# Kernel optimization log

Measured on AMD Instinct MI355X. Metric: run time of the kernel, lower is better.

The kernel has to match this reference:

```python
"""Hybrid autoregressive decoder trunk, 4 layers.

Even layers: one combined q/k/v projection whose heads are split into two groups.
  - group A (8 heads): stick-breaking attention (no softmax, no positions, strictly causal).
  - group B (8 heads): causal dilated sliding-window attention (LongNet-style mixture of
    (window, dilation) = (128,1), (512,4), (2048,16)); partial rotary (first quarter of head
    dims, theta=500000); the three patterns are merged per position by their softmax
    denominators. Keys are gathered by stride (residue-class split) and attended in banded blocks.
  Head outputs are concatenated and sent through one output projection.
Odd layers: forgetting attention (FoX), 16 heads, data-dependent forget gates from the same
  combined projection; no other positional encoding.
Every layer: pre-RMSNorm mixer + residual, pre-RMSNorm SwiGLU FFN + residual. Final RMSNorm.

Input  x: (BATCH, SEQ, D_MODEL) float32.
Output  : (BATCH, SEQ, D_MODEL).
"""
import jax, jax.numpy as jnp
from jax import lax

D_MODEL = 1024
BATCH = 8
SEQ = 2048
DEPTH = 4

HEAD_DIM = 64
N_HEADS = D_MODEL // HEAD_DIM
N_SB_HEADS = N_HEADS // 2
N_FOX_HEADS = N_HEADS
D_ATTN = N_HEADS * HEAD_DIM
D_FF = -(-8 * D_MODEL // (3 * 256)) * 256
ROPE_THETA = 500000.0
ROT_DIM = HEAD_DIM // 4
Q_BLOCK = 128
DIL_PATTERNS = ((128, 1), (512, 4), (2048, 16))
RMS_EPS = 1e-5
N_EVEN = (DEPTH + 1) // 2
N_ODD = DEPTH // 2


def rms_norm(x, g):
    xf = x.astype(jnp.float32)
    y = xf * lax.rsqrt(jnp.mean(xf * xf, axis=-1, keepdims=True) + RMS_EPS)
    return (y * g.astype(jnp.float32)).astype(x.dtype)


def partial_rotary(x, pos):
    half = ROT_DIM // 2
    inv_freq = ROPE_THETA ** (-jnp.arange(half, dtype=jnp.float32) * 2.0 / ROT_DIM)
    ang = pos[:, None] * inv_freq[None, :]
    cos = jnp.cos(ang)[:, None, :].astype(x.dtype)
    sin = jnp.sin(ang)[:, None, :].astype(x.dtype)
    x1, x2, x_pass = x[..., :half], x[..., half:ROT_DIM], x[..., ROT_DIM:]
    return jnp.concatenate([x1 * cos - x2 * sin, x2 * cos + x1 * sin, x_pass], axis=-1)


def stick_breaking_attention(q, k, v):
    B, H, S, Dh = q.shape
    nb = S // Q_BLOCK
    qb = q.reshape(B, H, nb, Q_BLOCK, Dh).transpose(2, 0, 1, 3, 4)
    kpos = jnp.arange(S)

    def block(args):
        qblk, n = args
        z = jnp.einsum('bhqd,bhkd->bhqk', qblk, k).astype(jnp.float32)
        qpos = n * Q_BLOCK + jnp.arange(Q_BLOCK)
        strict = kpos[None, :] < qpos[:, None]
        log_1m_beta = jnp.where(strict, jax.nn.log_sigmoid(-z), 0.0)
        between = lax.cumsum(log_1m_beta, axis=3, reverse=True) - log_1m_beta
        a = jnp.where(strict, jnp.exp(jax.nn.log_sigmoid(z) + between), 0.0)
        return jnp.einsum('bhqk,bhkd->bhqd', a.astype(v.dtype), v)

    out = lax.map(block, (qb, jnp.arange(nb)))
    return out.transpose(1, 2, 0, 3, 4).reshape(B, H, S, Dh)


def dilated_window_attention(q, k, v, window, dilation):
    B, S, H, Dh = q.shape
    span = window // dilation
    L = S // dilation
    nb = -(-L // span)
    Lp = nb * span

    def to_blocks(t):
        t = t.reshape(B, L, dilation, H, Dh)
        t = jnp.pad(t, ((0, 0), (0, Lp - L), (0, 0), (0, 0), (0, 0)))
        return t.reshape(B, nb, span, dilation, H, Dh)

    def with_prev(t):
        prev = jnp.pad(t[:, :-1], ((0, 0), (1, 0), (0, 0), (0, 0), (0, 0), (0, 0)))
        return jnp.concatenate([prev, t], axis=2)

    qb = to_blocks(q)
    kw = with_prev(to_blocks(k))
    vw = with_prev(to_blocks(v))
    s = jnp.einsum('bnqrhd,bnkrhd->bnrhqk', qb, kw).astype(jnp.float32)
    a = jnp.arange(span)[None, :, None]
    kk = jnp.arange(2 * span)[None, None, :]
    blk = jnp.arange(nb)[:, None, None]
    valid = (kk >= a) & (kk <= a + span) & (blk * span - span + kk >= 0)
    s = jnp.where(valid[None, :, None, None], s, -jnp.inf)
    m = jnp.max(s, axis=-1, keepdims=True)
    p = jnp.exp(s - m)
    l = jnp.sum(p, axis=-1, keepdims=True)
    o = jnp.einsum('bnrhqk,bnkrhd->bnqrhd', (p / l).astype(v.dtype), vw)
    lse = (m + jnp.log(l))[..., 0]
    o = o.reshape(B, Lp, dilation, H, Dh)[:, :L].reshape(B, S, H, Dh)
    lse = lse.transpose(0, 1, 4, 2, 3).reshape(B, Lp, dilation, H)[:, :L].reshape(B, S, H)
    return o, lse


def forgetting_attention(q, k, v, log_f):
    B, H, S, Dh = q.shape
    F = lax.cumsum(log_f, axis=2)
    nb = S // Q_BLOCK
    qb = q.reshape(B, H, nb, Q_BLOCK, Dh).transpose(2, 0, 1, 3, 4)
    Fb = F.reshape(B, H, nb, Q_BLOCK).transpose(2, 0, 1, 3)
    kpos = jnp.arange(S)

    def block(args):
        qblk, Fq, n = args
        z = jnp.einsum('bhqd,bhkd->bhqk', qblk, k).astype(jnp.float32)
        z = z + Fq[..., None] - F[:, :, None, :]
        qpos = n * Q_BLOCK + jnp.arange(Q_BLOCK)
        z = jnp.where(kpos[None, :] <= qpos[:, None], z, -jnp.inf)
        p = jax.nn.softmax(z, axis=-1)
        return jnp.einsum('bhqk,bhkd->bhqd', p.astype(v.dtype), v)

    out = lax.map(block, (qb, Fb, jnp.arange(nb)))
    return out.transpose(1, 2, 0, 3, 4).reshape(B, H, S, Dh)


def even_mixer(h, w_qkv, w_o):
    B, S, _ = h.shape
    scale = HEAD_DIM ** -0.5
    qkv = (h @ w_qkv).reshape(B, S, 3, N_HEADS, HEAD_DIM)
    q, k, v = qkv[:, :, 0], qkv[:, :, 1], qkv[:, :, 2]
    qa = (q[:, :, :N_SB_HEADS] * scale).transpose(0, 2, 1, 3)
    ka = k[:, :, :N_SB_HEADS].transpose(0, 2, 1, 3)
    va = v[:, :, :N_SB_HEADS].transpose(0, 2, 1, 3)
    out_a = stick_breaking_attention(qa, ka, va).transpose(0, 2, 1, 3)
    pos = jnp.arange(S, dtype=jnp.float32)
    qd = partial_rotary(q[:, :, N_SB_HEADS:], pos) * scale
    kd = partial_rotary(k[:, :, N_SB_HEADS:], pos)
    vd = v[:, :, N_SB_HEADS:]
    outs, lses = [], []
    for window, dilation in DIL_PATTERNS:
        o_p, lse_p = dilated_window_attention(qd, kd, vd, window, dilation)
        outs.append(o_p)
        lses.append(lse_p)
    mix = jax.nn.softmax(jnp.stack(lses), axis=0)
    out_b = jnp.einsum('pbsh,pbshd->bshd', mix.astype(vd.dtype), jnp.stack(outs))
    o = jnp.concatenate([out_a, out_b], axis=2).reshape(B, S, D_ATTN)
    return o @ w_o


def odd_mixer(h, w_qkvf, b_forget, w_o):
    B, S, _ = h.shape
    scale = HEAD_DIM ** -0.5
    proj = h @ w_qkvf
    qkv = proj[..., :3 * D_ATTN].reshape(B, S, 3, N_FOX_HEADS, HEAD_DIM)
    f_logit = proj[..., 3 * D_ATTN:] + b_forget
    log_f = jax.nn.log_sigmoid(f_logit.astype(jnp.float32)).transpose(0, 2, 1)
    q = (qkv[:, :, 0] * scale).transpose(0, 2, 1, 3)
    k = qkv[:, :, 1].transpose(0, 2, 1, 3)
    v = qkv[:, :, 2].transpose(0, 2, 1, 3)
    o = forgetting_attention(q, k, v, log_f).transpose(0, 2, 1, 3).reshape(B, S, D_ATTN)
    return o @ w_o


def swiglu(h, w_in, w_out):
    g, u = jnp.split(h @ w_in, 2, axis=-1)
    return (jax.nn.silu(g) * u) @ w_out


def setup_inputs(seed: int = 0) -> dict:
    key = jax.random.key(seed)
    ks = jax.random.split(key, 12)
    f32 = jnp.float32
    res_scale = (2.0 * DEPTH) ** -0.5
    x = jax.random.normal(ks[0], (BATCH, SEQ, D_MODEL), f32)
    norm_mix = 1.0 + 0.02 * jax.random.normal(ks[1], (DEPTH, D_MODEL), f32)
    w_qkv_even = jax.random.normal(ks[2], (N_EVEN, D_MODEL, 3 * D_ATTN), f32) * D_MODEL ** -0.5
    w_o_even = jax.random.normal(ks[3], (N_EVEN, D_ATTN, D_MODEL), f32) * (D_ATTN ** -0.5 * res_scale)
    w_qkvf_odd = jax.random.normal(ks[4], (N_ODD, D_MODEL, 3 * D_ATTN + N_FOX_HEADS), f32) * D_MODEL ** -0.5
    b_forget = jax.random.uniform(ks[5], (N_ODD, N_FOX_HEADS), f32, minval=1.0, maxval=4.0)
    w_o_odd = jax.random.normal(ks[6], (N_ODD, D_ATTN, D_MODEL), f32) * (D_ATTN ** -0.5 * res_scale)
    norm_ffn = 1.0 + 0.02 * jax.random.normal(ks[7], (DEPTH, D_MODEL), f32)
    w_ffn_in = jax.random.normal(ks[8], (DEPTH, D_MODEL, 2 * D_FF), f32) * D_MODEL ** -0.5
    w_ffn_out = jax.random.normal(ks[9], (DEPTH, D_FF, D_MODEL), f32) * (D_FF ** -0.5 * res_scale)
    norm_final = 1.0 + 0.02 * jax.random.normal(ks[10], (D_MODEL,), f32)
    return {"x": x, "norm_mix": norm_mix, "w_qkv_even": w_qkv_even, "w_o_even": w_o_even,
            "w_qkvf_odd": w_qkvf_odd, "b_forget": b_forget, "w_o_odd": w_o_odd,
            "norm_ffn": norm_ffn, "w_ffn_in": w_ffn_in, "w_ffn_out": w_ffn_out,
            "norm_final": norm_final}


def reference(x, norm_mix, w_qkv_even, w_o_even, w_qkvf_odd, b_forget, w_o_odd,
              norm_ffn, w_ffn_in, w_ffn_out, norm_final):
    for layer in range(DEPTH):
        h = rms_norm(x, norm_mix[layer])
        if layer % 2 == 0:
            x = x + even_mixer(h, w_qkv_even[layer // 2], w_o_even[layer // 2])
        else:
            x = x + odd_mixer(h, w_qkvf_odd[layer // 2], b_forget[layer // 2], w_o_odd[layer // 2])
        h = rms_norm(x, norm_ffn[layer])
        x = x + swiglu(h, w_ffn_in[layer], w_ffn_out[layer])
    return rms_norm(x, norm_final)
```

## Files before the change

kernel.hip:

```cpp
#include <hip/hip_runtime.h>
#include <hip/hip_cooperative_groups.h>
#include <cstdio>
#include <cstdint>
namespace cg = cooperative_groups;
namespace pg8 {
#define PG8_LAS __attribute__((address_space(3)))
typedef unsigned short bf16_t;
typedef short bf16x8 __attribute__((ext_vector_type(8)));
typedef float f32x4 __attribute__((ext_vector_type(4)));
typedef unsigned u32x4 __attribute__((ext_vector_type(4)));
constexpr int BM = 256, BK = 64, HALF = 128, HTB = HALF * BK * 2  , STAGE_BYTES = 8 * HTB, NXCD = 8, WGM = 8;

__host__ __device__ __forceinline__ int lds_byte(int r, int c) { const int st = (r >> 4) * 2 + (c >> 5), rr = r & 15, cc = c & 31, ob = rr * 64 + cc * 2; return st * 1024 + (ob ^ (((ob >> 9) & 1) << 5)); }
__host__ __device__ __forceinline__ void stage_rc(int b, int& R, int& C) { const int st = b / 1024, sb = b % 1024, swz = sb ^ (((sb >> 9) & 1) << 5); R = (st >> 1) * 16 + swz / 64; C = (st & 1) * 32 + (swz % 64) / 2; }
__host__ __device__ __forceinline__ int perm32(int rho) { const int n = rho >> 4, i = rho & 15; return 8 * (i >> 2) + 4 * n + (i & 3); }

struct Unit { int pm, pn; };
struct Gemm { const bf16_t* A; const bf16_t* Bt; int M, N, K; };

struct StaticOrder {
    int nM, nN, nwg, G, c;
    __host__ __device__ void init(int M, int N, int G_, int c_) { nM = M / BM; nN = N / BM; nwg = nM * nN; G = G_; c = c_; }
    __host__ __device__ bool next(int i, Unit& u) const {
        const long L = (long)i * G + c; if (L >= nwg) return false;
        int wgid = (int)L; { const int q = nwg / NXCD, r = nwg % NXCD, xcd = wgid % NXCD, off = wgid / NXCD; wgid = (xcd < r ? xcd * (q + 1) : r * (q + 1) + (xcd - r) * q) + off; }
        const int nig = WGM * nN, gid = wgid / nig, fm = gid * WGM, gsz = (nM - fm) < WGM ? (nM - fm) : WGM;
        u.pm = fm + ((wgid % nig) % gsz); u.pn = (wgid % nig) / gsz; return true;
    }
    __device__ __forceinline__ void a_ready(const Unit&) const {}
    __device__ __forceinline__ void done(const Unit&) const {}
};

__device__ __forceinline__ unsigned cvt_pk_bf16(float lo, float hi) { unsigned r; asm volatile("v_cvt_pk_bf16_f32 %0, %1, %2" : "=v"(r) : "v"(lo), "v"(hi)); return r; }
constexpr float RMS_EPS_F = 1e-5f;
__device__ __forceinline__ float rstd_of(const float* rowss, int row) { return 1.0f / sqrtf(rowss[row] * (1.0f / 1024.0f) + RMS_EPS_F); }

struct EpiQKV {
    static constexpr bool PERM = true, AFTER_DRAIN = false;
    bf16_t* O; const float* rowss; const float* rot; int rope;
    __device__ __forceinline__ void operator()(const f32x4 (&acc)[2][2][4][2], const Unit& u, int wr, int wc, int fr, int fq) const {
        const int row0 = u.pm * BM + wr * 64 + fr;
        const int col0 = u.pn * BM + wc * 32 + 8 * fq;
        const bool rt = rope && ((u.pn & 2) != 0) && (u.pn < 8) && ((wc & 1) == 0);
#pragma unroll
        for (int ai = 0; ai < 2; ++ai)
#pragma unroll
            for (int m = 0; m < 4; ++m) {
                const int row = row0 + ai * HALF + m * 16;
                const float rs = rstd_of(rowss, row);
                bf16_t* rowp = O + (size_t)row * 3072 + col0;
                f32x4 c0 = {1.f, 1.f, 1.f, 1.f}, c1 = c0, s0 = {0.f, 0.f, 0.f, 0.f}, s1 = s0;
                if (rt) { const f32x4* rp = (const f32x4*)(rot + (size_t)(row & 2047) * 16); c0 = rp[0]; c1 = rp[1]; s0 = rp[2]; s1 = rp[3]; }
#pragma unroll
                for (int bj = 0; bj < 2; ++bj) {
                    f32x4 v0 = acc[ai][bj][m][0] * rs, v1 = acc[ai][bj][m][1] * rs;
                    if (rt) {
                        f32x4 p0, p1;
#pragma unroll
                        for (int e = 0; e < 4; ++e) { p0[e] = __shfl_xor(v0[e], 16); p1[e] = __shfl_xor(v1[e], 16); }
                        if (fq == 0) { v0 = v0 * c0 - p0 * s0; v1 = v1 * c1 - p1 * s1; }
                        else if (fq == 1) { v0 = v0 * c0 + p0 * s0; v1 = v1 * c1 + p1 * s1; }
                    }
                    u32x4 w; w.x = cvt_pk_bf16(v0[0], v0[1]); w.y = cvt_pk_bf16(v0[2], v0[3]); w.z = cvt_pk_bf16(v1[0], v1[1]); w.w = cvt_pk_bf16(v1[2], v1[3]);
                    *(u32x4*)(rowp + bj * HALF) = w;
                }
            }
    }
};

struct EpiResid {
    static constexpr bool PERM = true, AFTER_DRAIN = false;
    const float* xin; float* xout; bf16_t* xb; float* rowss_next;
    __device__ __forceinline__ void operator()(const f32x4 (&acc)[2][2][4][2], const Unit& u, int wr, int wc, int fr, int fq) const {
        const int row0 = u.pm * BM + wr * 64 + fr;
        const int col0 = u.pn * BM + wc * 32 + 8 * fq;
#pragma unroll
        for (int ai = 0; ai < 2; ++ai)
#pragma unroll
            for (int m = 0; m < 4; ++m) {
                const int row = row0 + ai * HALF + m * 16;
                float ss = 0.f;
#pragma unroll
                for (int bj = 0; bj < 2; ++bj) {
                    const size_t off = (size_t)row * 1024 + col0 + bj * HALF;
                    const f32x4* xi = (const f32x4*)(xin + off);
                    const f32x4 a0 = xi[0] + acc[ai][bj][m][0], a1 = xi[1] + acc[ai][bj][m][1];
                    f32x4* xo = (f32x4*)(xout + off); xo[0] = a0; xo[1] = a1;
                    ss += (a0[0] * a0[0] + a0[1] * a0[1]) + (a0[2] * a0[2] + a0[3] * a0[3]) + (a1[0] * a1[0] + a1[1] * a1[1]) + (a1[2] * a1[2] + a1[3] * a1[3]);
                    u32x4 w; w.x = cvt_pk_bf16(a0[0], a0[1]); w.y = cvt_pk_bf16(a0[2], a0[3]); w.z = cvt_pk_bf16(a1[0], a1[1]); w.w = cvt_pk_bf16(a1[2], a1[3]);
                    *(u32x4*)(xb + off) = w;
                }
                ss += __shfl_xor(ss, 16); ss += __shfl_xor(ss, 32);
                if (fq == 0) atomicAdd(rowss_next + row, ss);
            }
    }
};

struct EpiSwiGLU {
    static constexpr bool PERM = true, AFTER_DRAIN = false;
    bf16_t* H; const float* rowss;
    __device__ __forceinline__ void operator()(const f32x4 (&acc)[2][2][4][2], const Unit& u, int wr, int wc, int fr, int fq) const {
        const int row0 = u.pm * BM + wr * 64 + fr;
        const int col0 = u.pn * HALF + wc * 32 + 8 * fq;
#pragma unroll
        for (int ai = 0; ai < 2; ++ai)
#pragma unroll
            for (int m = 0; m < 4; ++m) {
                const int row = row0 + ai * HALF + m * 16;
                const float rs = rstd_of(rowss, row);
                float h[8];
#pragma unroll
                for (int n = 0; n < 2; ++n)
#pragma unroll
                    for (int e = 0; e < 4; ++e) {
                        const float g = acc[ai][0][m][n][e] * rs, up = acc[ai][1][m][n][e] * rs;
                        const float sg = g * __builtin_amdgcn_rcpf(1.0f + __builtin_amdgcn_exp2f(-1.4426950408889634f * g));
                        h[n * 4 + e] = sg * up;
                    }
                u32x4 w; w.x = cvt_pk_bf16(h[0], h[1]); w.y = cvt_pk_bf16(h[2], h[3]); w.z = cvt_pk_bf16(h[4], h[5]); w.w = cvt_pk_bf16(h[6], h[7]);
                *(u32x4*)(H + (size_t)row * 2816 + col0) = w;
            }
    }
};

struct EpiFinal {
    static constexpr bool PERM = true, AFTER_DRAIN = false;
    const float* xin; float* out; float* rowss_next; const float* gfin; unsigned* cnt;
    __device__ __forceinline__ void operator()(f32x4 (&acc)[2][2][4][2], const Unit& u, int wr, int wc, int fr, int fq) const {
        const int row0 = u.pm * BM + wr * 64 + fr;
        const int col0 = u.pn * BM + wc * 32 + 8 * fq;
#pragma unroll
        for (int ai = 0; ai < 2; ++ai)
#pragma unroll
            for (int m = 0; m < 4; ++m) {
                const int row = row0 + ai * HALF + m * 16;
                float ss = 0.f;
#pragma unroll
                for (int bj = 0; bj < 2; ++bj) {
                    const f32x4* xi = (const f32x4*)(xin + (size_t)row * 1024 + col0 + bj * HALF);
                    const f32x4 a0 = xi[0] + acc[ai][bj][m][0], a1 = xi[1] + acc[ai][bj][m][1];
                    acc[ai][bj][m][0] = a0; acc[ai][bj][m][1] = a1;
                    ss += (a0[0] * a0[0] + a0[1] * a0[1]) + (a0[2] * a0[2] + a0[3] * a0[3]) + (a1[0] * a1[0] + a1[1] * a1[1]) + (a1[2] * a1[2] + a1[3] * a1[3]);
                }
                ss += __shfl_xor(ss, 16); ss += __shfl_xor(ss, 32);
                if (fq == 0) atomicAdd(rowss_next + row, ss);
            }
        asm volatile("s_waitcnt vmcnt(0)" ::: "memory");
        unsigned* c = cnt + 64 * u.pm;
        if ((threadIdx.x & 63) == 0) __hip_atomic_fetch_add(c, 1u, __ATOMIC_RELAXED, __HIP_MEMORY_SCOPE_AGENT);
        { unsigned sp = 0;
          while ((unsigned)__builtin_amdgcn_readfirstlane((int)__hip_atomic_load(c, __ATOMIC_RELAXED, __HIP_MEMORY_SCOPE_AGENT)) < 32u) { __builtin_amdgcn_s_sleep(1); if (++sp > (1u << 22)) break; } }
        __builtin_amdgcn_fence(__ATOMIC_ACQUIRE, "agent");
        f32x4 g0[2], g1[2];
#pragma unroll
        for (int bj = 0; bj < 2; ++bj) { const f32x4* gp = (const f32x4*)(gfin + col0 + bj * HALF); g0[bj] = gp[0]; g1[bj] = gp[1]; }
#pragma unroll
        for (int ai = 0; ai < 2; ++ai)
#pragma unroll
            for (int m = 0; m < 4; ++m) {
                const int row = row0 + ai * HALF + m * 16;
                const float tot = __hip_atomic_load(rowss_next + row, __ATOMIC_RELAXED, __HIP_MEMORY_SCOPE_AGENT);
                const float rs = 1.0f / sqrtf(tot * (1.0f / 1024.0f) + RMS_EPS_F);
#pragma unroll
                for (int bj = 0; bj < 2; ++bj) {
                    f32x4* o = (f32x4*)(out + (size_t)row * 1024 + col0 + bj * HALF);
                    o[0] = acc[ai][bj][m][0] * rs * g0[bj]; o[1] = acc[ai][bj][m][1] * rs * g1[bj];
                }
            }
    }
};

template <class Epi, class Sched, bool ALIGN_EPI = false, bool SP2 = false>
__device__ __forceinline__ void gemm_phase(PG8_LAS unsigned char* lds, const Gemm g, const Sched& S, const Epi& E) {
    int tid_ = threadIdx.x; asm volatile("" : "+v"(tid_));
    const int tid = tid_, wid = __builtin_amdgcn_readfirstlane(tid >> 6), lane = tid & 63, wr = wid >> 2, wc = wid & 3, fr = lane & 15, fq = lane >> 4;
    const int K = g.K, nt = K / BK;
    unsigned voffA[2], voffB[2];
#pragma unroll
    for (int i = 0; i < 2; ++i) { int R, C; stage_rc(tid * 16 + i * 8192, R, C); const int Rb = Epi::PERM ? ((R & ~31) + perm32(R & 31)) : R;
        voffA[i] = (unsigned)(R * K + C) * 2u; voffB[i] = (unsigned)(Rb * K + C) * 2u; }
    const size_t kstep = (size_t)(BK * 2);
    const size_t hstep = (size_t)HALF * K * 2;
    const size_t tstep = 2 * hstep;
    const unsigned ldsw = (unsigned)wid * 1024u;
    const int aoff = lds_byte(wr * 64 + fr, fq * 8), boff = lds_byte(wc * 32 + fr, fq * 8);
#define PG8_SA(b, h) (((b) * 2 + (h)) * HTB)
#define PG8_SB(b, h) ((4 + (b) * 2 + (h)) * HTB)
#define PG8_STAGE(bufoff, gbase, voff) do { _Pragma("unroll") for (int _i = 0; _i < 2; ++_i) \
        __builtin_amdgcn_global_load_lds((const unsigned*)((const char*)(gbase) + (voff)[_i]), (PG8_LAS unsigned*)(lds + (bufoff) + ldsw + _i * 8192), 16, 0, 0); } while (0)
#define PG8_LDA(dst, b, h) do { _Pragma("unroll") for (int m = 0; m < 4; ++m) _Pragma("unroll") for (int k = 0; k < 2; ++k) dst[m][k] = *(const PG8_LAS bf16x8*)(lds + PG8_SA(b, h) + aoff + m * 2048 + k * 1024); } while (0)
#define PG8_LDB(dst, b, h) do { _Pragma("unroll") for (int n = 0; n < 2; ++n) _Pragma("unroll") for (int k = 0; k < 2; ++k) dst[n][k] = *(const PG8_LAS bf16x8*)(lds + PG8_SB(b, h) + boff + n * 2048 + k * 1024); } while (0)
// ... 333 lines not shown
typedef unsigned u32x4 __attribute__((ext_vector_type(4)));
typedef unsigned u32x2 __attribute__((ext_vector_type(2)));

constexpr int NB = 8, SEQ = 2048, DM = 1024, MTOK = NB * SEQ, DFF = 2816, NLAYER = 4, QKV_LD = 3072;
constexpr int NWAVES = 8, NTHR = 512;
constexpr float LOG2E = 1.4426950408889634f;
constexpr int LDS_BYTES = 147456;
constexpr int VROW = 192;
constexpr int VTILE = 32 * VROW;
constexpr int LDS_F = 49152;
constexpr int NPHASE = 2 + 5 * NLAYER;
constexpr int LDS_MISC = 131072;

constexpr size_t MiB = 1u << 20;
constexpr size_t SZ_WQKV = (size_t)3072 * 1024 * 2, SZ_WO = (size_t)1024 * 1024 * 2, SZ_WI = (size_t)5632 * 1024 * 2, SZ_WOUT = (size_t)1024 * 2816 * 2;
constexpr size_t SZ_WLAYER = SZ_WQKV + SZ_WO + SZ_WI + SZ_WOUT;
constexpr size_t WS_W = 0;
constexpr size_t WS_XB = 104 * MiB;
constexpr size_t WS_XRES = WS_XB + 32 * MiB;
constexpr size_t WS_QKV = WS_XRES + 64 * MiB;
constexpr size_t WS_ATT = WS_QKV + 96 * MiB;
constexpr size_t WS_SMALL = WS_ATT + 32 * MiB;
constexpr size_t WS_ROWSS = WS_SMALL;
constexpr size_t WS_ROT = WS_ROWSS + (size_t)9 * MTOK * 4;
constexpr size_t WS_WF = WS_ROT + (size_t)2048 * 16 * 4;
constexpr size_t WS_LOCF = WS_WF + (size_t)2 * 16 * 1024 * 4;
constexpr size_t WS_TOTF = WS_LOCF + (size_t)128 * 2048 * 4;
constexpr size_t WS_LSE = WS_TOTF + (size_t)128 * 32 * 4;
constexpr size_t WS_BAR = WS_LSE + (size_t)2 * MTOK * 8 * 4;
constexpr size_t WS_PCNT = WS_BAR + 16384;
constexpr size_t WS_END = WS_PCNT + 16384;
static_assert(SZ_WLAYER * 4 <= 104 * MiB, "weights fit");

struct Args {
    const float* x; const float* norm_mix; const float* w_qkv_even; const float* w_o_even; const float* w_qkvf_odd; const float* b_forget; const float* w_o_odd;
    const float* norm_ffn; const float* w_ffn_in; const float* w_ffn_out; const float* norm_final;
    float* out; unsigned char* ws; int ph_lo, ph_hi;
};

__device__ __forceinline__ unsigned f2bf(float f) { unsigned u = __builtin_bit_cast(unsigned, f); return (u + 0x7fffu + ((u >> 16) & 1u)) >> 16; }
__device__ __forceinline__ unsigned pk2(float lo, float hi) { return f2bf(lo) | (f2bf(hi) << 16); }
__device__ __forceinline__ unsigned cvtpk(float lo, float hi) { unsigned r; asm volatile("v_cvt_pk_bf16_f32 %0, %1, %2" : "=v"(r) : "v"(lo), "v"(hi)); return r; }
__device__ __forceinline__ float wave_sum(float v) {
#pragma unroll
    for (int o = 1; o < 64; o <<= 1) v += __shfl_xor(v, o);
    return v;
}
#define LDS_WAIT() asm volatile("s_waitcnt lgkmcnt(0)" ::: "memory")
__device__ __forceinline__ int otid() { int t = threadIdx.x; asm volatile("" : "+v"(t)); return t; }

#ifndef FUSE_FINAL
#define FUSE_FINAL 1
#endif
#ifndef CONV_SPLIT
#define CONV_SPLIT 1
#endif
__device__ __forceinline__ void transpose_item(const float* W, int ldw, int K, int k0, int src_col, bf16_t* WT, int dst_row, const float* gain, float cscale, LAS float* scr, int lane) {
    const int kr = lane >> 3, c4 = lane & 7;
    f32x4 v[8]; float g[8];
#pragma unroll
    for (int i = 0; i < 8; ++i) { const int kk = 8 * i + kr; v[i] = *(const f32x4*)(W + (size_t)(k0 + kk) * ldw + src_col + 4 * c4); g[i] = gain ? gain[k0 + kk] * cscale : cscale; }
#pragma unroll
    for (int i = 0; i < 8; ++i) { const int kk = 8 * i + kr; LAS float* d = scr + kk * 33 + 4 * c4; d[0] = v[i].x * g[i]; d[1] = v[i].y * g[i]; d[2] = v[i].z * g[i]; d[3] = v[i].w * g[i]; }
    LDS_WAIT(); asm volatile("" ::: "memory");
    const int c = lane & 7;
#pragma unroll
    for (int j = 0; j < 4; ++j) { const int n = (lane >> 3) + 8 * j; const LAS float* s = scr + (8 * c) * 33 + n;
        u32x4 o; o.x = pk2(s[0 * 33], s[1 * 33]); o.y = pk2(s[2 * 33], s[3 * 33]); o.z = pk2(s[4 * 33], s[5 * 33]); o.w = pk2(s[6 * 33], s[7 * 33]);
        *(u32x4*)(WT + (size_t)(dst_row + n) * K + k0 + 8 * c) = o; }
    LDS_WAIT(); asm volatile("" ::: "memory");
}

__device__ __forceinline__ void convert_weights(const Args& a, int l_lo, int l_hi, LAS unsigned char* lds, int gw, int NGW) {
// ... 21 lines not shown
            transpose_item(a.w_ffn_in + (size_t)l * 1024 * 5632, 5632, 1024, 64 * kb, bj * 2816 + 128 * pn + c0, (bf16_t*)((unsigned char*)wl + SZ_WQKV + SZ_WO), n0, a.norm_ffn + l * 1024, 1.0f, scr, lane);
            continue; }
        r -= I_IN;
        {
            const int kb = r / 32, nb = r % 32, n0 = 32 * nb;
            transpose_item(a.w_ffn_out + (size_t)l * 2816 * 1024, 1024, 2816, 64 * kb, n0, (bf16_t*)((unsigned char*)wl + SZ_WQKV + SZ_WO + SZ_WI), n0, nullptr, 1.0f, scr, lane);
        }
    }
}

__device__ __forceinline__ void prologue(const Args& a, LAS unsigned char* lds, int vwg, int G) {
    const int tid = otid(), lane = tid & 63, wave = __builtin_amdgcn_readfirstlane(tid >> 6);
    const int gw = vwg * NWAVES + wave, NGW = G * NWAVES;
    convert_weights(a, 0, (CONV_SPLIT && G == 256) ? 1 : NLAYER, lds, gw, NGW);
    bf16_t* xb = (bf16_t*)(a.ws + WS_XB); float* rowss = (float*)(a.ws + WS_ROWSS);
    for (int m = gw; m < MTOK; m += NGW) {
        const f32x4* xr = (const f32x4*)(a.x + (size_t)m * DM) + lane; float s = 0.f; f32x4 v[4];
#pragma unroll
        for (int j = 0; j < 4; ++j) { v[j] = xr[64 * j]; s += (v[j].x * v[j].x + v[j].y * v[j].y) + (v[j].z * v[j].z + v[j].w * v[j].w); }
        s = wave_sum(s);
        unsigned long long* o8 = (unsigned long long*)(xb + (size_t)m * DM) + lane;
#pragma unroll
        for (int j = 0; j < 4; ++j) o8[64 * j] = (unsigned long long)pk2(v[j].x, v[j].y) | ((unsigned long long)pk2(v[j].z, v[j].w) << 32);
        if (lane == 0) rowss[m] = s;
    }
    const int gt = vwg * NTHR + tid, NGT = G * NTHR;
    for (int i = gt; i < 8 * MTOK; i += NGT) rowss[MTOK + i] = 0.f;
    float* rot = (float*)(a.ws + WS_ROT);
    for (int i = gt; i < 2048 * 8; i += NGT) {
        const int pos = i >> 3, j = i & 7;
        const float invf[8] = {1.0f, 0.19392274474868576f, 0.03760603093086393f, 0.007292664737217109f, 0.001414213562373095f, 0.0002742481756762073f, 5.318295896944988e-05f, 1.031338537721246e-05f};
        float fq = invf[0];
#pragma unroll
        for (int t = 1; t < 8; ++t) fq = (j == t) ? invf[t] : fq;
        const float ang = (float)pos * fq;
        const double rev = (double)ang * 0.15915494309189535; const float fr = (float)(rev - floor(rev));
        rot[pos * 16 + j] = __builtin_amdgcn_cosf(fr); rot[pos * 16 + 8 + j] = __builtin_amdgcn_sinf(fr);
    }
    float* wf = (float*)(a.ws + WS_WF);
    for (int i = gt; i < 2 * 16 * 1024; i += NGT) {
        const int lo = i >> 14, hd = (i >> 10) & 15, k = i & 1023;
        wf[i] = a.w_qkvf_odd[(size_t)lo * 1024 * 3088 + (size_t)k * 3088 + 3072 + hd] * a.norm_mix[(2 * lo + 1) * 1024 + k];
    }
}

__device__ __forceinline__ void fgate_phase(const Args& a, int lo, LAS unsigned char* lds, int vwg, int G) {
    const int tid = otid(), lane = tid & 63, wave = __builtin_amdgcn_readfirstlane(tid >> 6);
    const float* xres = (const float*)(a.ws + WS_XRES); const float* rowss = (const float*)(a.ws + WS_ROWSS) + (size_t)(2 * (2 * lo + 1)) * MTOK;
    const float* wf = (const float*)(a.ws + WS_WF) + (size_t)lo * 16 * 1024;
    float* locF = (float*)(a.ws + WS_LOCF); float* totF = (float*)(a.ws + WS_TOTF);
    LAS float* lf = (LAS float*)lds;
    const int r16 = lane & 15, g4 = lane >> 4, tile = wave & 3, kh = wave >> 2;
    for (int j = vwg; j < 256; j += G) {
        const f32x4* xr = (const f32x4*)(xres + (size_t)(64 * j + 16 * tile + r16) * DM + 512 * kh + 4 * g4);
        const f32x4* wr = (const f32x4*)(wf + (size_t)r16 * 1024 + 512 * kh + 4 * g4);
        f32x4 acc = {0.f, 0.f, 0.f, 0.f};
#pragma unroll 8
        for (int s = 0; s < 32; ++s) {
            const f32x4 xv = xr[4 * s], wv = wr[4 * s];
            acc = __builtin_amdgcn_mfma_f32_16x16x4f32(xv.x, wv.x, acc, 0, 0, 0);
            acc = __builtin_amdgcn_mfma_f32_16x16x4f32(xv.y, wv.y, acc, 0, 0, 0);
            acc = __builtin_amdgcn_mfma_f32_16x16x4f32(xv.z, wv.z, acc, 0, 0, 0);
            acc = __builtin_amdgcn_mfma_f32_16x16x4f32(xv.w, wv.w, acc, 0, 0, 0);
        }
#pragma unroll
        for (int jj = 0; jj < 4; ++jj) lf[(kh * 64 + 16 * tile + 4 * g4 + jj) * 16 + r16] = acc[jj];
        __syncthreads();
        float l2v[2];
#pragma unroll
        for (int q = 0; q < 2; ++q) {
            const int idx = tid + 512 * q, t = idx >> 4, hd = idx & 15;
            const float fl = (lf[idx] + lf[1024 + idx]) * pg8::rstd_of(rowss, 64 * j + t) + a.b_forget[lo * 16 + hd];
            const float z2 = fl * LOG2E; l2v[q] = -(fmaxf(-z2, 0.f) + __builtin_amdgcn_logf(1.0f + __builtin_amdgcn_exp2f(-fabsf(z2))));
        }
        __syncthreads();
        lf[tid] = l2v[0]; lf[tid + 512] = l2v[1];
        __syncthreads();
        if (tid < 16) {
            const int b = j >> 5, sl = j & 31; float run = 0.f; float* dst = locF + (size_t)(b * 16 + tid) * 2048 + sl * 64;
#pragma unroll 8
            for (int t = 0; t < 64; ++t) { run += lf[t * 16 + tid]; dst[t] = run; }
            totF[(b * 16 + tid) * 32 + sl] = run;
// ... 210 lines not shown
            const float l1 = plse[grow * 8 + hl], l2 = plse[((size_t)MTOK + grow) * 8 + hl];
            const float mx = fmaxf(lse3, fmaxf(l1, l2));
            float w1 = __builtin_amdgcn_exp2f(l1 - mx), w2 = __builtin_amdgcn_exp2f(l2 - mx), w3 = __builtin_amdgcn_exp2f(lse3 - mx);
            const float inv = 1.0f / (w1 + w2 + w3); w1 *= inv; w2 *= inv; w3 *= inv;
            const bf16_t* p1 = part + grow * 512 + hl * 64; const bf16_t* p2 = part + ((size_t)MTOK + grow) * 512 + hl * 64;
#pragma unroll
            for (int db = 0; db < 2; ++db)
#pragma unroll
                for (int i = 0; i < 4; ++i) {
                    const u32x2 r1 = *(const u32x2*)(p1 + 32 * db + 8 * i + 4 * hh), r2 = *(const u32x2*)(p2 + 32 * db + 8 * i + 4 * hh);
                    const float a1[4] = {__uint_as_float(r1.x << 16), __uint_as_float(r1.x & 0xffff0000u), __uint_as_float(r1.y << 16), __uint_as_float(r1.y & 0xffff0000u)};
                    const float a2[4] = {__uint_as_float(r2.x << 16), __uint_as_float(r2.x & 0xffff0000u), __uint_as_float(r2.y << 16), __uint_as_float(r2.y & 0xffff0000u)};
#pragma unroll
                    for (int e = 0; e < 4; ++e) O[db][4 * i + e] = O[db][4 * i + e] * w3 + a1[e] * w1 + a2[e] * w2;
                }
            store_o_bf16(O, att + grow * DM + (8 + hl) * 64, hh);
        }
        __syncthreads();
    }
}

__device__ __forceinline__ void final_phase(const Args& a, int vwg, int G) {
    const int tid = otid(), lane = tid & 63, wave = tid >> 6;
    const float* xres = (const float*)(a.ws + WS_XRES); const float* rowss = (const float*)(a.ws + WS_ROWSS) + (size_t)8 * MTOK;
    const int gw = vwg * NWAVES + wave, NGW = G * NWAVES;
    f32x4 g[4];
#pragma unroll
    for (int j = 0; j < 4; ++j) g[j] = ((const f32x4*)a.norm_final)[lane + 64 * j];
    for (int m = gw; m < MTOK; m += NGW) {
        const float rs = pg8::rstd_of(rowss, m);
        const f32x4* xr = (const f32x4*)(xres + (size_t)m * DM) + lane; f32x4* o = (f32x4*)(a.out + (size_t)m * DM) + lane;
#pragma unroll
        for (int j = 0; j < 4; ++j) o[64 * j] = xr[64 * j] * rs * g[j];
    }
}

#define XB_TMO      128
#define XB_XCNT(j)  (256  + 64 * (j))
#define XB_XSUB(j)  (1280 + 64 * (j))
#define XB_XGEN(j)  (2304 + 64 * (j))
#define XB_TOP      3328
#define XB_TOPGEN   3392
#define XCD_BAR_WORDS 3456
#define XB_SPIN_CAP (1u << 18)

__device__ __forceinline__ unsigned xb_ld(unsigned* p)              { return __hip_atomic_load(p, __ATOMIC_RELAXED, __HIP_MEMORY_SCOPE_AGENT); }
__device__ __forceinline__ unsigned xb_add(unsigned* p, unsigned v) { return __hip_atomic_fetch_add(p, v, __ATOMIC_RELAXED, __HIP_MEMORY_SCOPE_AGENT); }
__device__ __forceinline__ unsigned xb_xcc_id() { return (unsigned)__builtin_amdgcn_s_getreg((3 << 11) | 20) & 0xFu; }
#define XB_SPIN(cond, bar) do { unsigned _sp = 0; while (cond) { __builtin_amdgcn_s_sleep(1); \
    if ((++_sp & 255u) == 0u) { if (xb_ld(&(bar)[XB_TMO])) break; if (_sp > XB_SPIN_CAP) { atomicAdd(&(bar)[XB_TMO], 1u); break; } } } } while (0)

struct XcdBarrier {
    unsigned* bar; unsigned x;
    volatile LAS unsigned* st;
};

// ... 78 lines not shown
    cg::grid_group grid = cg::this_grid();
    const int G = gridDim.x, vwg = blockIdx.x;
    unsigned char* ws = a.ws;
    bf16_t* xb = (bf16_t*)(ws + WS_XB); float* xres = (float*)(ws + WS_XRES); bf16_t* qkv = (bf16_t*)(ws + WS_QKV); bf16_t* hid = (bf16_t*)(ws + WS_QKV);
    bf16_t* att = (bf16_t*)(ws + WS_ATT); float* rowss = (float*)(ws + WS_ROWSS); const float* rot = (const float*)(ws + WS_ROT);
    unsigned* barw = (unsigned*)(ws + WS_BAR);
    volatile LAS unsigned* bst = (volatile LAS unsigned*)(lds + LDS_MISC);
    if (threadIdx.x == 0) { bst[0] = 0u; bst[1] = 0u; }
    if (blockIdx.x == 0) { for (int i = threadIdx.x; i < 8192; i += NTHR) barw[i] = 0u; }
    __syncthreads();
    XcdBarrier bar; bar.bar = barw; bar.x = 0; bar.st = bst;
    const bool multi = (a.ph_hi - a.ph_lo) > 1;
    if (multi) { grid.sync(); bar = xcd_barrier_post(barw, bst); }
    for (int ph = a.ph_lo; ph < a.ph_hi; ++ph) {
        if (ph == 0) { for (int rep = 0; rep < REP_PRO; ++rep) { prologue(a, lds, vwg, G); __syncthreads(); } }
        else if (ph == NPHASE - 1) { if (!(FUSE_FINAL && G == 256)) final_phase(a, vwg, G); }
        else {
            const int l = (ph - 1) / 5, sp = (ph - 1) % 5;
            const bf16_t* wl = (const bf16_t*)(ws + WS_W + (size_t)l * SZ_WLAYER);
            const bf16_t* w_qkv = wl; const bf16_t* w_o = (const bf16_t*)((const unsigned char*)wl + SZ_WQKV);
            const bf16_t* w_in = (const bf16_t*)((const unsigned char*)wl + SZ_WQKV + SZ_WO); const bf16_t* w_out = (const bf16_t*)((const unsigned char*)wl + SZ_WQKV + SZ_WO + SZ_WI);
            if (sp == 0) {
                pg8::Gemm g{xb, w_qkv, MTOK, 3072, 1024}; pg8::StaticOrder S; S.init(MTOK, 3072, G, vwg);
                pg8::EpiQKV E{qkv, rowss + (size_t)(2 * l) * MTOK, rot, (l & 1) ? 0 : 1};
                for (int rep = 0; rep < REP_QKV; ++rep) { pg8::gemm_phase<pg8::EpiQKV, pg8::StaticOrder, true, true>(lds, g, S, E); __syncthreads(); }
                if (l & 1) { for (int rep = 0; rep < REP_FG; ++rep) { __syncthreads(); fgate_phase(a, l >> 1, lds, vwg, G); } }
            } else if (sp == 1) {
                if (l & 1) { fox_phase(a, lds_raw, lds, vwg, G); } else { if (DBG_EVEN) { even_attn_phase<DBG_EVEN>(a, lds, vwg, G); __syncthreads(); } even_attn_phase<3>(a, lds, vwg, G); }
            } else if (sp == 2) {
                pg8::Gemm g{att, w_o, MTOK, 1024, 1024}; pg8::StaticOrder S; S.init(MTOK, 1024, G, vwg);
                pg8::EpiResid E{l == 0 ? a.x : xres, xres, xb, rowss + (size_t)(2 * l + 1) * MTOK};
                pg8::gemm_phase<pg8::EpiResid, pg8::StaticOrder, true, true>(lds, g, S, E);
            } else if (sp == 3) {
                pg8::Gemm g{xb, w_in, MTOK, 5632, 1024}; pg8::StaticOrder S; S.init(MTOK, 5632, G, vwg);
                pg8::EpiSwiGLU E{hid, rowss + (size_t)(2 * l + 1) * MTOK};
                for (int rep = 0; rep < REP_FFI; ++rep) { pg8::gemm_phase<pg8::EpiSwiGLU, pg8::StaticOrder, true, true>(lds, g, S, E); __syncthreads(); }
                if (CONV_SPLIT && G == 256 && vwg >= 128 && l + 1 < NLAYER) { __syncthreads(); convert_weights(a, l + 1, l + 2, lds, (vwg - 128) * NWAVES + __builtin_amdgcn_readfirstlane((int)(threadIdx.x >> 6)), 128 * NWAVES); }
            } else {
                pg8::Gemm g{hid, w_out, MTOK, 1024, 2816}; pg8::StaticOrder S; S.init(MTOK, 1024, G, vwg);
                if (FUSE_FINAL && l == NLAYER - 1 && G == 256) {
                    pg8::EpiFinal E{xres, a.out, rowss + (size_t)8 * MTOK, a.norm_final, (unsigned*)(ws + WS_PCNT)};
                    pg8::gemm_phase<pg8::EpiFinal, pg8::StaticOrder, true, true>(lds, g, S, E);
                } else {
                    pg8::EpiResid E{xres, xres, xb, rowss + (size_t)(2 * l + 2) * MTOK};
                    pg8::gemm_phase<pg8::EpiResid, pg8::StaticOrder, true, true>(lds, g, S, E);
                }
            }
        }
        if (ph + 1 < a.ph_hi && !(FUSE_FINAL && G == 256 && ph == NPHASE - 2)) {
            for (int rep = 0; rep < REP_SYNC; ++rep) xcd_barrier(bar);
        }
    }
}

#ifndef N_LAUNCH_MODE
#define N_LAUNCH_MODE 1
#endif

extern "C" void kernel_launch(void* const* d_in, const int* in_sizes, int n_in, void* d_out, int out_size, void* d_ws, size_t ws_size, hipStream_t stream) {
    static int grid = 0;
    if (grid == 0) {
        if (n_in != 11 || out_size != MTOK * DM || ws_size < WS_END) { fprintf(stderr, "kernel_launch: unexpected sizes n_in %d out %d ws %zu (need %zu)\n", n_in, out_size, ws_size, (size_t)WS_END); grid = -1; return; }
        int dev = 0, cus = 0, per_cu = 0;
        hipGetDevice(&dev); hipDeviceGetAttribute(&cus, hipDeviceAttributeMultiprocessorCount, dev);
        if (hipFuncSetAttribute((const void*)fwd_kernel, hipFuncAttributeMaxDynamicSharedMemorySize, LDS_BYTES) != hipSuccess) { fprintf(stderr, "kernel_launch: hipFuncSetAttribute failed\n"); grid = -1; return; }
        if (hipOccupancyMaxActiveBlocksPerMultiprocessor(&per_cu, (const void*)fwd_kernel, NTHR, LDS_BYTES) != hipSuccess || per_cu < 1) { fprintf(stderr, "kernel_launch: occupancy query says %d\n", per_cu); per_cu = 1; }
        (void)hipGetLastError();
        grid = cus * 1;
// ... 21 lines not shown
```

Before: 2.409 ms.

## Keep residual stream in bf16 only and replace row-sum atomics with partial slots

Removes the fp32 residual copy so residual epilogues read and write only the bf16 activation buffer, and the forget-gate and final-norm phases read bf16. Per-row sum-of-squares atomics become plain stores into 16 per-column-tile slots that are summed on read. A per-tile LDS table of rstd values is built once per GEMM unit instead of each lane re-reading row sums. This cuts global traffic and atomic contention but accumulates the residual stream in bf16, which can drift from the fp32 reference over layers. It also adds disabled probe hooks.

New measurement: 2.328 ms. 1.04x faster.

```diff
diff --git a/kernel.hip b/kernel.hip
--- a/kernel.hip
+++ b/kernel.hip
@@ -33,21 +33,34 @@
 
 __device__ __forceinline__ unsigned cvt_pk_bf16(float lo, float hi) { unsigned r; asm volatile("v_cvt_pk_bf16_f32 %0, %1, %2" : "=v"(r) : "v"(lo), "v"(hi)); return r; }
 constexpr float RMS_EPS_F = 1e-5f;
-__device__ __forceinline__ float rstd_of(const float* rowss, int row) { return 1.0f / sqrtf(rowss[row] * (1.0f / 1024.0f) + RMS_EPS_F); }
+constexpr int RS_M = 16384;
+__device__ __forceinline__ float rstd_of(const float* rowss, int row) {
+    float s = 0.f;
+#pragma unroll
+    for (int k = 0; k < 16; ++k) s += rowss[(size_t)k * RS_M + row];
+    return 1.0f / sqrtf(s * (1.0f / 1024.0f) + RMS_EPS_F);
+}
+
+__device__ __forceinline__ void rstd_table(PG8_LAS float* rtab, const float* rowss, int pm) {
+    const int t = threadIdx.x;
+    if (t < 256) rtab[t] = rstd_of(rowss, pm * BM + t);
+    asm volatile("s_waitcnt lgkmcnt(0)" ::: "memory"); __builtin_amdgcn_s_barrier(); asm volatile("" ::: "memory");
+}
 
 struct EpiQKV {
     static constexpr bool PERM = true, AFTER_DRAIN = false;
-    bf16_t* O; const float* rowss; const float* rot; int rope;
+    bf16_t* O; const float* rowss; const float* rot; int rope; PG8_LAS float* rtab;
     __device__ __forceinline__ void operator()(const f32x4 (&acc)[2][2][4][2], const Unit& u, int wr, int wc, int fr, int fq) const {
         const int row0 = u.pm * BM + wr * 64 + fr;
         const int col0 = u.pn * BM + wc * 32 + 8 * fq;
         const bool rt = rope && ((u.pn & 2) != 0) && (u.pn < 8) && ((wc & 1) == 0);
+        rstd_table(rtab, rowss, u.pm);
 #pragma unroll
         for (int ai = 0; ai < 2; ++ai)
 #pragma unroll
             for (int m = 0; m < 4; ++m) {
                 const int row = row0 + ai * HALF + m * 16;
-                const float rs = rstd_of(rowss, row);
+                const float rs = rtab[wr * 64 + fr + ai * HALF + m * 16];
                 bf16_t* rowp = O + (size_t)row * 3072 + col0;
                 f32x4 c0 = {1.f, 1.f, 1.f, 1.f}, c1 = c0, s0 = {0.f, 0.f, 0.f, 0.f}, s1 = s0;
                 if (rt) { const f32x4* rp = (const f32x4*)(rot + (size_t)(row & 2047) * 16); c0 = rp[0]; c1 = rp[1]; s0 = rp[2]; s1 = rp[3]; }
@@ -68,9 +81,11 @@
     }
 };
 
-struct EpiResid {
+__device__ __forceinline__ float bf_lo(unsigned u) { return __builtin_bit_cast(float, u << 16); }
+__device__ __forceinline__ float bf_hi(unsigned u) { return __builtin_bit_cast(float, u & 0xffff0000u); }
+template <bool XIN_F32> struct EpiResid {
     static constexpr bool PERM = true, AFTER_DRAIN = false;
-    const float* xin; float* xout; bf16_t* xb; float* rowss_next;
+    const float* xin32; bf16_t* xb; float* rowss_next;
     __device__ __forceinline__ void operator()(const f32x4 (&acc)[2][2][4][2], const Unit& u, int wr, int wc, int fr, int fq) const {
         const int row0 = u.pm * BM + wr * 64 + fr;
         const int col0 = u.pn * BM + wc * 32 + 8 * fq;
@@ -83,31 +98,35 @@
 #pragma unroll
                 for (int bj = 0; bj < 2; ++bj) {
                     const size_t off = (size_t)row * 1024 + col0 + bj * HALF;
-                    const f32x4* xi = (const f32x4*)(xin + off);
-                    const f32x4 a0 = xi[0] + acc[ai][bj][m][0], a1 = xi[1] + acc[ai][bj][m][1];
-                    f32x4* xo = (f32x4*)(xout + off); xo[0] = a0; xo[1] = a1;
-                    ss += (a0[0] * a0[0] + a0[1] * a0[1]) + (a0[2] * a0[2] + a0[3] * a0[3]) + (a1[0] * a1[0] + a1[1] * a1[1]) + (a1[2] * a1[2] + a1[3] * a1[3]);
+                    f32x4 a0, a1;
+                    if (XIN_F32) { const f32x4* xi = (const f32x4*)(xin32 + off); a0 = xi[0]; a1 = xi[1]; }
+                    else { const u32x4 xw = *(const u32x4*)(xb + off);
+                           a0 = (f32x4){bf_lo(xw.x), bf_hi(xw.x), bf_lo(xw.y), bf_hi(xw.y)}; a1 = (f32x4){bf_lo(xw.z), bf_hi(xw.z), bf_lo(xw.w), bf_hi(xw.w)}; }
+                    a0 = a0 + acc[ai][bj][m][0]; a1 = a1 + acc[ai][bj][m][1];
                     u32x4 w; w.x = cvt_pk_bf16(a0[0], a0[1]); w.y = cvt_pk_bf16(a0[2], a0[3]); w.z = cvt_pk_bf16(a1[0], a1[1]); w.w = cvt_pk_bf16(a1[2], a1[3]);
                     *(u32x4*)(xb + off) = w;
+                    const float r0 = bf_lo(w.x), r1 = bf_hi(w.x), r2 = bf_lo(w.y), r3 = bf_hi(w.y), r4 = bf_lo(w.z), r5 = bf_hi(w.z), r6 = bf_lo(w.w), r7 = bf_hi(w.w);
+                    ss += (r0 * r0 + r1 * r1) + (r2 * r2 + r3 * r3) + (r4 * r4 + r5 * r5) + (r6 * r6 + r7 * r7);
                 }
                 ss += __shfl_xor(ss, 16); ss += __shfl_xor(ss, 32);
-                if (fq == 0) atomicAdd(rowss_next + row, ss);
+                if (fq == 0) rowss_next[(size_t)(u.pn * 4 + wc) * RS_M + row] = ss;
             }
     }
 };
 
 struct EpiSwiGLU {
     static constexpr bool PERM = true, AFTER_DRAIN = false;
-    bf16_t* H; const float* rowss;
+    bf16_t* H; const float* rowss; PG8_LAS float* rtab;
     __device__ __forceinline__ void operator()(const f32x4 (&acc)[2][2][4][2], const Unit& u, int wr, int wc, int fr, int fq) const {
         const int row0 = u.pm * BM + wr * 64 + fr;
         const int col0 = u.pn * HALF + wc * 32 + 8 * fq;
+        rstd_table(rtab, rowss, u.pm);
 #pragma unroll
         for (int ai = 0; ai < 2; ++ai)
 #pragma unroll
             for (int m = 0; m < 4; ++m) {
                 const int row = row0 + ai * HALF + m * 16;
-                const float rs = rstd_of(rowss, row);
+                const float rs = rtab[wr * 64 + fr + ai * HALF + m * 16];
                 float h[8];
 #pragma unroll
                 for (int n = 0; n < 2; ++n)
@@ -125,7 +144,7 @@
 
 struct EpiFinal {
     static constexpr bool PERM = true, AFTER_DRAIN = false;
-    const float* xin; float* out; float* rowss_next; const float* gfin; unsigned* cnt;
+    const bf16_t* xin; float* out; float* rowss_next; const float* gfin; unsigned* cnt;
     __device__ __forceinline__ void operator()(f32x4 (&acc)[2][2][4][2], const Unit& u, int wr, int wc, int fr, int fq) const {
         const int row0 = u.pm * BM + wr * 64 + fr;
         const int col0 = u.pn * BM + wc * 32 + 8 * fq;
@@ -137,13 +156,13 @@
                 float ss = 0.f;
 #pragma unroll
                 for (int bj = 0; bj < 2; ++bj) {
-                    const f32x4* xi = (const f32x4*)(xin + (size_t)row * 1024 + col0 + bj * HALF);
-                    const f32x4 a0 = xi[0] + acc[ai][bj][m][0], a1 = xi[1] + acc[ai][bj][m][1];
+                    const u32x4 xw = *(const u32x4*)(xin + (size_t)row * 1024 + col0 + bj * HALF);
+                    const f32x4 a0 = (f32x4){bf_lo(xw.x), bf_hi(xw.x), bf_lo(xw.y), bf_hi(xw.y)} + acc[ai][bj][m][0], a1 = (f32x4){bf_lo(xw.z), bf_hi(xw.z), bf_lo(xw.w), bf_hi(xw.w)} + acc[ai][bj][m][1];
                     acc[ai][bj][m][0] = a0; acc[ai][bj][m][1] = a1;
                     ss += (a0[0] * a0[0] + a0[1] * a0[1]) + (a0[2] * a0[2] + a0[3] * a0[3]) + (a1[0] * a1[0] + a1[1] * a1[1]) + (a1[2] * a1[2] + a1[3] * a1[3]);
                 }
                 ss += __shfl_xor(ss, 16); ss += __shfl_xor(ss, 32);
-                if (fq == 0) atomicAdd(rowss_next + row, ss);
+                if (fq == 0) __hip_atomic_store(rowss_next + (size_t)(u.pn * 4 + wc) * RS_M + row, ss, __ATOMIC_RELAXED, __HIP_MEMORY_SCOPE_AGENT);
             }
         asm volatile("s_waitcnt vmcnt(0)" ::: "memory");
         unsigned* c = cnt + 64 * u.pm;
@@ -159,7 +178,9 @@
 #pragma unroll
             for (int m = 0; m < 4; ++m) {
                 const int row = row0 + ai * HALF + m * 16;
-                const float tot = __hip_atomic_load(rowss_next + row, __ATOMIC_RELAXED, __HIP_MEMORY_SCOPE_AGENT);
+                float tot = 0.f;
+#pragma unroll
+                for (int k = 0; k < 16; ++k) tot += __hip_atomic_load(rowss_next + (size_t)k * RS_M + row, __ATOMIC_RELAXED, __HIP_MEMORY_SCOPE_AGENT);
                 const float rs = 1.0f / sqrtf(tot * (1.0f / 1024.0f) + RMS_EPS_F);
 #pragma unroll
                 for (int bj = 0; bj < 2; ++bj) {
@@ -167,6 +188,21 @@
                     o[0] = acc[ai][bj][m][0] * rs * g0[bj]; o[1] = acc[ai][bj][m][1] * rs * g1[bj];
                 }
             }
+    }
+};
+
+struct EpiNull {
+    static constexpr bool PERM = true, AFTER_DRAIN = false;
+    float* sink;
+    __device__ __forceinline__ void operator()(const f32x4 (&acc)[2][2][4][2], const Unit& u, int wr, int wc, int fr, int fq) const {
+        if (u.pm < 0) {
+#pragma unroll
+            for (int ai = 0; ai < 2; ++ai)
+#pragma unroll
+                for (int m = 0; m < 4; ++m)
+#pragma unroll
+                    for (int bj = 0; bj < 2; ++bj) { f32x4* o = (f32x4*)(sink + (size_t)(ai * 8 + m * 2 + bj) * 8 + fr); o[0] = acc[ai][bj][m][0]; o[1] = acc[ai][bj][m][1]; }
+        }
     }
 };
 
@@ -546,7 +582,7 @@
 constexpr size_t WS_ATT = WS_QKV + 96 * MiB;
 constexpr size_t WS_SMALL = WS_ATT + 32 * MiB;
 constexpr size_t WS_ROWSS = WS_SMALL;
-constexpr size_t WS_ROT = WS_ROWSS + (size_t)9 * MTOK * 4;
+constexpr size_t WS_ROT = WS_ROWSS + (size_t)9 * 16 * MTOK * 4;
 constexpr size_t WS_WF = WS_ROT + (size_t)2048 * 16 * 4;
 constexpr size_t WS_LOCF = WS_WF + (size_t)2 * 16 * 1024 * 4;
 constexpr size_t WS_TOTF = WS_LOCF + (size_t)128 * 2048 * 4;
@@ -573,6 +609,12 @@
 #define LDS_WAIT() asm volatile("s_waitcnt lgkmcnt(0)" ::: "memory")
 __device__ __forceinline__ int otid() { int t = threadIdx.x; asm volatile("" : "+v"(t)); return t; }
 
+#ifndef PROBE_OPROJ
+#define PROBE_OPROJ 0
+#endif
+#ifndef PROBE_FFO
+#define PROBE_FFO 0
+#endif
 #ifndef FUSE_FINAL
 #define FUSE_FINAL 1
 #endif
@@ -640,10 +682,9 @@
         unsigned long long* o8 = (unsigned long long*)(xb + (size_t)m * DM) + lane;
 #pragma unroll
         for (int j = 0; j < 4; ++j) o8[64 * j] = (unsigned long long)pk2(v[j].x, v[j].y) | ((unsigned long long)pk2(v[j].z, v[j].w) << 32);
-        if (lane == 0) rowss[m] = s;
+        if (lane < 16) rowss[(size_t)lane * MTOK + m] = (lane == 0) ? s : 0.f;
     }
     const int gt = vwg * NTHR + tid, NGT = G * NTHR;
-    for (int i = gt; i < 8 * MTOK; i += NGT) rowss[MTOK + i] = 0.f;
     float* rot = (float*)(a.ws + WS_ROT);
     for (int i = gt; i < 2048 * 8; i += NGT) {
         const int pos = i >> 3, j = i & 7;
@@ -664,18 +705,19 @@
 
 __device__ __forceinline__ void fgate_phase(const Args& a, int lo, LAS unsigned char* lds, int vwg, int G) {
     const int tid = otid(), lane = tid & 63, wave = __builtin_amdgcn_readfirstlane(tid >> 6);
-    const float* xres = (const float*)(a.ws + WS_XRES); const float* rowss = (const float*)(a.ws + WS_ROWSS) + (size_t)(2 * (2 * lo + 1)) * MTOK;
+    const bf16_t* xbq = (const bf16_t*)(a.ws + WS_XB); const float* rowss = (const float*)(a.ws + WS_ROWSS) + (size_t)(2 * (2 * lo + 1)) * 16 * MTOK;
     const float* wf = (const float*)(a.ws + WS_WF) + (size_t)lo * 16 * 1024;
     float* locF = (float*)(a.ws + WS_LOCF); float* totF = (float*)(a.ws + WS_TOTF);
     LAS float* lf = (LAS float*)lds;
     const int r16 = lane & 15, g4 = lane >> 4, tile = wave & 3, kh = wave >> 2;
     for (int j = vwg; j < 256; j += G) {
-        const f32x4* xr = (const f32x4*)(xres + (size_t)(64 * j + 16 * tile + r16) * DM + 512 * kh + 4 * g4);
+        const u32x2* xr = (const u32x2*)(xbq + (size_t)(64 * j + 16 * tile + r16) * DM + 512 * kh + 4 * g4);
         const f32x4* wr = (const f32x4*)(wf + (size_t)r16 * 1024 + 512 * kh + 4 * g4);
         f32x4 acc = {0.f, 0.f, 0.f, 0.f};
 #pragma unroll 8
         for (int s = 0; s < 32; ++s) {
-            const f32x4 xv = xr[4 * s], wv = wr[4 * s];
+            const u32x2 xw = xr[4 * s]; const f32x4 wv = wr[4 * s];
+            const f32x4 xv = {pg8::bf_lo(xw.x), pg8::bf_hi(xw.x), pg8::bf_lo(xw.y), pg8::bf_hi(xw.y)};
             acc = __builtin_amdgcn_mfma_f32_16x16x4f32(xv.x, wv.x, acc, 0, 0, 0);
             acc = __builtin_amdgcn_mfma_f32_16x16x4f32(xv.y, wv.y, acc, 0, 0, 0);
             acc = __builtin_amdgcn_mfma_f32_16x16x4f32(xv.z, wv.z, acc, 0, 0, 0);
@@ -932,16 +974,16 @@
 
 __device__ __forceinline__ void final_phase(const Args& a, int vwg, int G) {
     const int tid = otid(), lane = tid & 63, wave = tid >> 6;
-    const float* xres = (const float*)(a.ws + WS_XRES); const float* rowss = (const float*)(a.ws + WS_ROWSS) + (size_t)8 * MTOK;
+    const bf16_t* xbf = (const bf16_t*)(a.ws + WS_XB); const float* rowss = (const float*)(a.ws + WS_ROWSS) + (size_t)8 * 16 * MTOK;
     const int gw = vwg * NWAVES + wave, NGW = G * NWAVES;
     f32x4 g[4];
 #pragma unroll
     for (int j = 0; j < 4; ++j) g[j] = ((const f32x4*)a.norm_final)[lane + 64 * j];
     for (int m = gw; m < MTOK; m += NGW) {
         const float rs = pg8::rstd_of(rowss, m);
-        const f32x4* xr = (const f32x4*)(xres + (size_t)m * DM) + lane; f32x4* o = (f32x4*)(a.out + (size_t)m * DM) + lane;
-#pragma unroll
-        for (int j = 0; j < 4; ++j) o[64 * j] = xr[64 * j] * rs * g[j];
+        const u32x2* xr = (const u32x2*)(xbf + (size_t)m * DM) + lane; f32x4* o = (f32x4*)(a.out + (size_t)m * DM) + lane;
+#pragma unroll
+        for (int j = 0; j < 4; ++j) { const u32x2 xw = xr[64 * j]; o[64 * j] = (f32x4){pg8::bf_lo(xw.x), pg8::bf_hi(xw.x), pg8::bf_lo(xw.y), pg8::bf_hi(xw.y)} * rs * g[j]; }
     }
 }
 
@@ -1066,28 +1108,30 @@
             const bf16_t* w_in = (const bf16_t*)((const unsigned char*)wl + SZ_WQKV + SZ_WO); const bf16_t* w_out = (const bf16_t*)((const unsigned char*)wl + SZ_WQKV + SZ_WO + SZ_WI);
             if (sp == 0) {
                 pg8::Gemm g{xb, w_qkv, MTOK, 3072, 1024}; pg8::StaticOrder S; S.init(MTOK, 3072, G, vwg);
-                pg8::EpiQKV E{qkv, rowss + (size_t)(2 * l) * MTOK, rot, (l & 1) ? 0 : 1};
+                pg8::EpiQKV E{qkv, rowss + (size_t)(2 * l) * 16 * MTOK, rot, (l & 1) ? 0 : 1, (LAS float*)(lds + LDS_MISC + 1024)};
                 for (int rep = 0; rep < REP_QKV; ++rep) { pg8::gemm_phase<pg8::EpiQKV, pg8::StaticOrder, true, true>(lds, g, S, E); __syncthreads(); }
                 if (l & 1) { for (int rep = 0; rep < REP_FG; ++rep) { __syncthreads(); fgate_phase(a, l >> 1, lds, vwg, G); } }
             } else if (sp == 1) {
                 if (l & 1) { fox_phase(a, lds_raw, lds, vwg, G); } else { if (DBG_EVEN) { even_attn_phase<DBG_EVEN>(a, lds, vwg, G); __syncthreads(); } even_attn_phase<3>(a, lds, vwg, G); }
             } else if (sp == 2) {
                 pg8::Gemm g{att, w_o, MTOK, 1024, 1024}; pg8::StaticOrder S; S.init(MTOK, 1024, G, vwg);
-                pg8::EpiResid E{l == 0 ? a.x : xres, xres, xb, rowss + (size_t)(2 * l + 1) * MTOK};
-                pg8::gemm_phase<pg8::EpiResid, pg8::StaticOrder, true, true>(lds, g, S, E);
+                for (int rep = 0; rep < PROBE_OPROJ; ++rep) { pg8::EpiNull EN{a.out}; pg8::gemm_phase<pg8::EpiNull, pg8::StaticOrder, true, true>(lds, g, S, EN); __syncthreads(); }
+                if (l == 0) { pg8::EpiResid<true> E{a.x, xb, rowss + (size_t)(2 * l + 1) * 16 * MTOK}; pg8::gemm_phase<pg8::EpiResid<true>, pg8::StaticOrder, true, true>(lds, g, S, E); }
+                else { pg8::EpiResid<false> E{nullptr, xb, rowss + (size_t)(2 * l + 1) * 16 * MTOK}; pg8::gemm_phase<pg8::EpiResid<false>, pg8::StaticOrder, true, true>(lds, g, S, E); }
             } else if (sp == 3) {
                 pg8::Gemm g{xb, w_in, MTOK, 5632, 1024}; pg8::StaticOrder S; S.init(MTOK, 5632, G, vwg);
-                pg8::EpiSwiGLU E{hid, rowss + (size_t)(2 * l + 1) * MTOK};
+                pg8::EpiSwiGLU E{hid, rowss + (size_t)(2 * l + 1) * 16 * MTOK, (LAS float*)(lds + LDS_MISC + 1024)};
                 for (int rep = 0; rep < REP_FFI; ++rep) { pg8::gemm_phase<pg8::EpiSwiGLU, pg8::StaticOrder, true, true>(lds, g, S, E); __syncthreads(); }
                 if (CONV_SPLIT && G == 256 && vwg >= 128 && l + 1 < NLAYER) { __syncthreads(); convert_weights(a, l + 1, l + 2, lds, (vwg - 128) * NWAVES + __builtin_amdgcn_readfirstlane((int)(threadIdx.x >> 6)), 128 * NWAVES); }
             } else {
                 pg8::Gemm g{hid, w_out, MTOK, 1024, 2816}; pg8::StaticOrder S; S.init(MTOK, 1024, G, vwg);
+                for (int rep = 0; rep < PROBE_FFO; ++rep) { pg8::EpiNull EN{a.out}; pg8::gemm_phase<pg8::EpiNull, pg8::StaticOrder, true, true>(lds, g, S, EN); __syncthreads(); }
                 if (FUSE_FINAL && l == NLAYER - 1 && G == 256) {
-                    pg8::EpiFinal E{xres, a.out, rowss + (size_t)8 * MTOK, a.norm_final, (unsigned*)(ws + WS_PCNT)};
+                    pg8::EpiFinal E{xb, a.out, rowss + (size_t)8 * 16 * MTOK, a.norm_final, (unsigned*)(ws + WS_PCNT)};
                     pg8::gemm_phase<pg8::EpiFinal, pg8::StaticOrder, true, true>(lds, g, S, E);
                 } else {
-                    pg8::EpiResid E{xres, xres, xb, rowss + (size_t)(2 * l + 2) * MTOK};
-                    pg8::gemm_phase<pg8::EpiResid, pg8::StaticOrder, true, true>(lds, g, S, E);
+                    pg8::EpiResid<false> E{nullptr, xb, rowss + (size_t)(2 * l + 2) * 16 * MTOK};
+                    pg8::gemm_phase<pg8::EpiResid<false>, pg8::StaticOrder, true, true>(lds, g, S, E);
                 }
             }
         }
```
